# Performance work log

Hardware: AMD Instinct MI355X
Metric: run time of the kernel (lower is better)

Reference implementation:

```python
import math
import jax, jax.numpy as jnp
from jax import lax
import numpy as np

D_MODEL = 2048
BATCH = 1
SEQ = 8192
DEPTH = 4

BRANCH_WIDTH = 1024
N_BRANCH = 3
DIL_PAIRS = ((128, 1), (512, 4), (2048, 16))
N_DIL_GROUPS = 3
A_HEADS = 8
A_HEAD_DIM = 128
HY_BANDS = 16
HY_EMB_DIM = 1 + 2 * HY_BANDS
HY_FFN = 64
HY_ORDER = 2
HY_SHORT = 3
HY_TARGET = 1e-2
HY_FAST_PCT = 0.3
HY_SLOW_PCT = 1.5
C_HEADS = 8
C_QK_DIM = 64
C_V_DIM = 128
Q_BLOCK = 128
N_BUCKETS = 32
REL_MAX_DIST = 1024
N_BIAS_HEADS = N_DIL_GROUPS * A_HEADS + C_HEADS
NORM_EPS = 1e-6
NEG = -1e30

A_QKV_COLS = N_DIL_GROUPS * 3 * A_HEADS * A_HEAD_DIM
B_IN_COLS = (HY_ORDER + 1) * BRANCH_WIDTH
C_QKV_COLS = 2 * 2 * C_HEADS * C_QK_DIM + C_HEADS * C_V_DIM
MERGE_COLS = N_BRANCH * D_MODEL
COL_SIZES = (A_QKV_COLS, BRANCH_WIDTH, B_IN_COLS, BRANCH_WIDTH, C_QKV_COLS, BRANCH_WIDTH, MERGE_COLS)
IN_COLS = int(sum(COL_SIZES))
SPLITS = [int(s) for s in np.cumsum(COL_SIZES)[:-1]]


def rms_norm(x, g):
    xf = x.astype(jnp.float32)
    y = xf * lax.rsqrt(jnp.mean(xf * xf, axis=-1, keepdims=True) + NORM_EPS)
    return (y * g.astype(jnp.float32)).astype(x.dtype)


def t5_bucket(rel):
    nb = N_BUCKETS // 2
    max_exact = nb // 2
    ret = (rel > 0).astype(jnp.int32) * nb
    n = jnp.abs(rel)
    nf = jnp.maximum(n, 1).astype(jnp.float32)
    large = max_exact + (jnp.log(nf / max_exact) / math.log(REL_MAX_DIST / max_exact) * (nb - max_exact)).astype(jnp.int32)
    large = jnp.minimum(large, nb - 1)
    return ret + jnp.where(n < max_exact, n, large)


def dilated_group(q, k, v, bias_tab, dil, reach):
    B, S, H, hd = q.shape
    n = S // dil
    blk = reach
    nb = -(-n // blk)
    n_pad = nb * blk

    def split_res(t):
        return t.reshape(B, n, dil, H, hd).transpose(0, 2, 3, 1, 4)

    qs, ks, vs = split_res(q), split_res(k), split_res(v)
    qb = jnp.pad(qs, ((0, 0), (0, 0), (0, 0), (0, n_pad - n), (0, 0))).reshape(B, dil, H, nb, blk, hd)

    def band(t):
        tp = jnp.pad(t, ((0, 0), (0, 0), (0, 0), (blk, n_pad - n + blk), (0, 0)))
        tb = tp.reshape(B, dil, H, nb + 2, blk, hd)
        return jnp.concatenate([tb[:, :, :, :-2], tb[:, :, :, 1:-1], tb[:, :, :, 2:]], axis=4)

    kb, vb = band(ks), band(vs)
    t_idx = jnp.arange(blk)[:, None]
    u_idx = jnp.arange(3 * blk)[None, :]
    rel = u_idx - blk - t_idx
    m_k = jnp.arange(nb)[:, None, None] * blk - blk + u_idx
    valid = (jnp.abs(rel) <= reach)[None] & (m_k >= 0) & (m_k < n)
    bias = bias_tab[t5_bucket(rel * dil)].astype(jnp.float32).transpose(2, 0, 1)
    scale = 1.0 / math.sqrt(hd)
    logits = jnp.einsum('bdhnqc,bdhnkc->bdhnqk', qb, kb, preferred_element_type=jnp.float32) * scale
    logits = jnp.where(valid[None, None, None], logits + bias[None, None, :, None], NEG)
    lse = jax.nn.logsumexp(logits, axis=-1)
    p = jnp.exp(logits - lse[..., None])
    o = jnp.einsum('bdhnqk,bdhnkc->bdhnqc', p.astype(v.dtype), vb)
    o = o.reshape(B, dil, H, n_pad, hd)[:, :, :, :n].transpose(0, 3, 1, 2, 4).reshape(B, S, H, hd)
    lse = lse.reshape(B, dil, H, n_pad)[..., :n].transpose(0, 3, 1, 2).reshape(B, S, H)
    return o, lse


def diff_attention(q, k, v, lam, bias_tab):
    B, S, H, _, dq = q.shape
    nqb = S // Q_BLOCK
    qb = q.reshape(B, nqb, Q_BLOCK, H, 2, dq).transpose(1, 0, 2, 3, 4, 5)
    kpos = jnp.arange(S)
    scale = 1.0 / math.sqrt(dq)

    def one_block(args):
        qblk, bi = args
        qpos = bi * Q_BLOCK + jnp.arange(Q_BLOCK)
        bias = bias_tab[t5_bucket(kpos[None, :] - qpos[:, None])].astype(jnp.float32).transpose(2, 0, 1)
        logits = jnp.einsum('bqhcd,bkhcd->bhcqk', qblk, k, preferred_element_type=jnp.float32) * scale
        p = jax.nn.softmax(logits + bias[None, :, None], axis=-1)
        a = p[:, :, 0] - lam * p[:, :, 1]
        return jnp.einsum('bhqk,bkhd->bqhd', a.astype(v.dtype), v)

    o = lax.map(one_block, (qb, jnp.arange(nqb)))
    return o.transpose(1, 0, 2, 3, 4).reshape(B, S, H, v.shape[-1])


def short_conv(u, w):
    C = u.shape[-1]
    pad = HY_SHORT // 2
    return lax.conv_general_dilated(u, w[:, None, :].astype(u.dtype), window_strides=(1,), padding=((pad, pad),),
                                    dimension_numbers=('NWC', 'WIO', 'NWC'), feature_group_count=C)


def hyena_filters(L, w1, b1, freq, w2, b2, w3):
    f32 = jnp.float32
    t = jnp.linspace(0.0, 1.0, L, dtype=f32)[:, None]
    w = 2.0 * math.pi * jnp.arange(L, dtype=f32)[:, None] / L
    fb = jnp.linspace(1e-4, HY_BANDS - 1, HY_BANDS, dtype=f32)[None]
    z = jnp.concatenate([t, jnp.cos(fb * w), -jnp.sin(fb * w)], axis=-1)
    freq = freq.astype(f32)
    hid = jnp.sin(freq[0] * (z @ w1.astype(f32) + b1.astype(f32)))
    hid = jnp.sin(freq[1] * (hid @ w2.astype(f32) + b2.astype(f32)))
    h = (hid @ w3.astype(f32)).reshape(L, HY_ORDER, 2, BRANCH_WIDTH)
    max_decay = math.log(HY_TARGET) / HY_FAST_PCT
    min_decay = math.log(HY_TARGET) / HY_SLOW_PCT
    deltas = jnp.linspace(min_decay, max_decay, BRANCH_WIDTH, dtype=f32)
    decay = jnp.exp(-t * jnp.abs(deltas)[None])
    return h * decay[:, None, None, :]


def fft_conv(z, h):
    L = z.shape[1]
    n = 2 * L
    Z = jnp.fft.rfft(z, n=n, axis=1)
    Hf = jnp.fft.rfft(h, n=n, axis=0)
    return jnp.fft.irfft(Z * Hf[None], n=n, axis=1)[:, :L]


def bidir_long_conv(z, h_fwd, h_bwd, skip):
    zf = z.astype(jnp.float32)
    y = fft_conv(zf, h_fwd) + jnp.flip(fft_conv(jnp.flip(zf, 1), h_bwd), 1) + skip.astype(jnp.float32) * zf
    return y.astype(z.dtype)


def setup_inputs(seed: int = 0) -> dict:
    key = jax.random.key(seed)
    ks = jax.random.split(key, 20)
    f32 = jnp.float32
    nrm = lambda k, shape, s: jax.random.normal(k, shape, f32) * s
    return {
        "x": nrm(ks[0], (BATCH, SEQ, D_MODEL), 1.0),
        "norm_g": 1.0 + nrm(ks[1], (DEPTH, D_MODEL), 0.02),
        "final_g": 1.0 + nrm(ks[2], (D_MODEL,), 0.02),
        "w_in": nrm(ks[3], (DEPTH, D_MODEL, IN_COLS), D_MODEL ** -0.5),
        "merge_b": nrm(ks[4], (DEPTH, N_BRANCH, D_MODEL), 0.02),
        "rel_bias": nrm(ks[5], (N_BUCKETS, N_BIAS_HEADS), 0.2),
        "hy_conv": nrm(ks[6], (DEPTH, HY_SHORT, B_IN_COLS), HY_SHORT ** -0.5),
        "hy_w1": nrm(ks[7], (DEPTH, HY_EMB_DIM, HY_FFN), HY_EMB_DIM ** -0.5),
        "hy_b1": nrm(ks[8], (DEPTH, HY_FFN), 0.1),
        "hy_freq": 1.0 + nrm(ks[9], (DEPTH, 2, HY_FFN), 0.05),
        "hy_w2": nrm(ks[10], (DEPTH, HY_FFN, HY_FFN), HY_FFN ** -0.5),
        "hy_b2": nrm(ks[11], (DEPTH, HY_FFN), 0.1),
        "hy_w3": nrm(ks[12], (DEPTH, HY_FFN, HY_ORDER * 2 * BRANCH_WIDTH), 0.05 * HY_FFN ** -0.5),
        "hy_skip": nrm(ks[13], (DEPTH, HY_ORDER, BRANCH_WIDTH), 0.5),
        "diff_lam": nrm(ks[14], (DEPTH, 4, C_QK_DIM), 0.1),
        "diff_g": 1.0 + nrm(ks[15], (DEPTH, C_V_DIM), 0.02),
        "w_proj": nrm(ks[16], (DEPTH, N_BRANCH, BRANCH_WIDTH, D_MODEL), BRANCH_WIDTH ** -0.5),
        "w_out": nrm(ks[17], (DEPTH, D_MODEL, D_MODEL), D_MODEL ** -0.5),
    }


def reference(x, norm_g, final_g, w_in, merge_b, rel_bias, hy_conv, hy_w1, hy_b1, hy_freq, hy_w2, hy_b2, hy_w3,
              hy_skip, diff_lam, diff_g, w_proj, w_out):
    B, S, _ = x.shape
    W = BRANCH_WIDTH
    for l in range(DEPTH):
        h = rms_norm(x, norm_g[l])
        proj = h @ w_in[l]
        a_qkv, a_gate, b_in, b_gate, c_qkv, c_gate, merge = jnp.split(proj, SPLITS, axis=-1)

        a_qkv = a_qkv.reshape(B, S, N_DIL_GROUPS, 3, A_HEADS, A_HEAD_DIM)
        outs, lses = [], []
        for g, (win, dil) in enumerate(DIL_PAIRS):
            o_g, lse_g = dilated_group(a_qkv[:, :, g, 0], a_qkv[:, :, g, 1], a_qkv[:, :, g, 2],
                                       rel_bias[:, g * A_HEADS:(g + 1) * A_HEADS], dil, win // (2 * dil))
            outs.append(o_g)
            lses.append(lse_g)
        wts = jax.nn.softmax(jnp.stack(lses), axis=0)
        a_out = jnp.einsum('gbsh,gbshd->bshd', wts, jnp.stack(outs).astype(jnp.float32)).astype(x.dtype)
        a_out = a_out.reshape(B, S, W) * jax.nn.silu(a_gate)

        u = short_conv(b_in, hy_conv[l])
        v, x1, x2 = jnp.split(u, 3, axis=-1)
        filt = hyena_filters(S, hy_w1[l], hy_b1[l], hy_freq[l], hy_w2[l], hy_b2[l], hy_w3[l])
        z = v
        for o, gate in enumerate((x1, x2)):
            z = gate * bidir_long_conv(z, filt[:, o, 0], filt[:, o, 1], hy_skip[l, o])
        b_out = z * jax.nn.silu(b_gate)

        qk_w = 2 * C_HEADS * C_QK_DIM
        cq = c_qkv[..., :qk_w].reshape(B, S, C_HEADS, 2, C_QK_DIM)
        ck = c_qkv[..., qk_w:2 * qk_w].reshape(B, S, C_HEADS, 2, C_QK_DIM)
        cv = c_qkv[..., 2 * qk_w:].reshape(B, S, C_HEADS, C_V_DIM)
        lam_init = 0.8 - 0.6 * math.exp(-0.3 * l)
        dl = diff_lam[l].astype(jnp.float32)
        lam = jnp.exp(jnp.sum(dl[0] * dl[1])) - jnp.exp(jnp.sum(dl[2] * dl[3])) + lam_init
        c_o = diff_attention(cq, ck, cv, lam, rel_bias[:, N_DIL_GROUPS * A_HEADS:])
        c_o = rms_norm(c_o, diff_g[l]) * (1.0 - lam_init)
        c_out = c_o.reshape(B, S, W) * jax.nn.silu(c_gate)

        branches = jnp.stack([a_out, b_out, c_out], axis=2)
        proj_b = jnp.einsum('bsnw,nwd->bsnd', branches, w_proj[l])
        gates = jax.nn.sigmoid(merge.reshape(B, S, N_BRANCH, D_MODEL) + merge_b[l])
        y = jnp.sum(gates * proj_b, axis=2)
        x = x + y @ w_out[l]
    return rms_norm(x, final_g)
```

## Files before the change

kernel.hip:

```cpp
#include <hip/hip_runtime.h>
#include <hip/hip_cooperative_groups.h>
#include <cstdio>
namespace cg = cooperative_groups;
#define DI __device__ __forceinline__
#define LAS __attribute__((address_space(3)))
typedef unsigned short bf16_t;
typedef short bf16x8 __attribute__((ext_vector_type(8)));
typedef short s16x4 __attribute__((ext_vector_type(4)));
typedef float f32x4 __attribute__((ext_vector_type(4)));
typedef float f32x16 __attribute__((ext_vector_type(16)));
typedef float f32x2 __attribute__((ext_vector_type(2)));
typedef float cf __attribute__((ext_vector_type(2)));
typedef __bf16 bf16x2n __attribute__((ext_vector_type(2)));
typedef unsigned u32x2 __attribute__((ext_vector_type(2)));
typedef unsigned u32x4 __attribute__((ext_vector_type(4)));

DI unsigned pk2(float lo, float hi) { f32x2 v = {lo, hi}; return __builtin_bit_cast(unsigned, __builtin_convertvector(v, bf16x2n)); }
DI float bflo(unsigned u) { return __uint_as_float(u << 16); }
DI float bfhi(unsigned u) { return __uint_as_float(u & 0xffff0000u); }
DI float silu_f(float x) { return x / (1.0f + __expf(-x)); }
DI float sigm_f(float x) { return 1.0f / (1.0f + __expf(-x)); }

DI int tidx() { int t = threadIdx.x; asm volatile("" : "+v"(t)); return t; }

constexpr int S = 8192, D = 2048, NIN = 24576, DEPTH = 4;
constexpr int C_AGATE = 9216, C_BIN = 10240, C_BGATE = 13312, C_CQKV = 14336, C_CGATE = 17408, C_MERGE = 18432;
constexpr float LOG2E = 1.4426950408889634f;
constexpr int NTHR = 512, NWAVES = 8;
constexpr int LDS_MAIN = 143360, LDS_AUX = 16384, LDS_BYTES = LDS_MAIN + LDS_AUX;

constexpr size_t WS_WIN  = 0;
constexpr size_t WS_WPR  = WS_WIN  + (size_t)DEPTH * NIN * D * 2;
constexpr size_t WS_WOUT = WS_WPR  + (size_t)DEPTH * 3 * D * 1024 * 2;
constexpr size_t WS_SPEC = WS_WOUT + (size_t)DEPTH * D * D * 2;
constexpr size_t WS_HID2 = WS_SPEC + (size_t)DEPTH * 2 * 512 * 8208 * 16;
constexpr size_t WS_BIAS = WS_HID2 + (size_t)DEPTH * S * 64 * 4;
constexpr size_t WS_X    = WS_BIAS + 524288;
constexpr size_t WS_H    = WS_X    + (size_t)S * D * 4;
constexpr size_t WS_PROJ = WS_H    + (size_t)S * D * 2;
constexpr size_t WS_BINT = WS_PROJ + (size_t)S * NIN * 2;
constexpr size_t WS_VTA  = WS_BINT + (size_t)3072 * S * 4;
constexpr size_t WS_VTC  = WS_VTA  + (size_t)3 * 1024 * S * 2;
constexpr size_t WS_OA   = WS_VTC  + (size_t)1024 * S * 2;
constexpr size_t WS_LSEA = WS_OA   + (size_t)3 * S * 1024 * 4;
constexpr size_t WS_Z2T  = WS_LSEA + (size_t)3 * S * 8 * 4;
constexpr size_t WS_BR   = WS_Z2T  + (size_t)1024 * S * 4;
constexpr size_t WS_YF   = WS_BR   + (size_t)3 * S * 1024 * 2;
constexpr size_t WS_YB   = WS_YF   + (size_t)S * D * 4;
constexpr size_t WS_CTMP = WS_YB   + (size_t)S * D * 2;
constexpr size_t WS_BAR  = WS_CTMP + (size_t)S * 1024 * 4;
constexpr size_t WS_TT   = WS_BAR + 16384;
constexpr size_t WS_END  = WS_TT + (size_t)DEPTH * 4096 * S * 4;

struct Params {
    const float* in[18];
    float* out;
    unsigned char* ws;
    int ph_lo, ph_hi;
};
enum { I_X = 0, I_NORMG, I_FINALG, I_WIN, I_MERGEB, I_RELB, I_HYCONV, I_HYW1, I_HYB1, I_HYFREQ, I_HYW2, I_HYB2, I_HYW3, I_HYSKIP, I_DLAM, I_DG, I_WPROJ, I_WOUT };

namespace pg8 {
constexpr int BM = 256, BK = 64, HALF = 128, HTB = HALF * BK * 2, NXCD = 8, WGM = 8;
DI int lds_byte(int r, int c) { const int st = (r >> 4) * 2 + (c >> 5), rr = r & 15, cc = c & 31, ob = rr * 64 + cc * 2; return st * 1024 + (ob ^ (((ob >> 9) & 1) << 5)); }
DI void stage_rc(int b, int& R, int& C) { const int st = b / 1024, sb = b % 1024, swz = sb ^ (((sb >> 9) & 1) << 5); R = (st >> 1) * 16 + swz / 64; C = (st & 1) * 32 + (swz % 64) / 2; }
DI int perm32(int rho) { const int n = rho >> 4, i = rho & 15; return 8 * (i >> 2) + 4 * n + (i & 3); }
struct Unit { int pm, pn; };
struct Gemm { const bf16_t* A; const bf16_t* Bt; int M, N, K; };
struct StaticOrder {
    int nM, nN, nwg, G, c;
    DI void init(int M, int N, int G_, int c_) { nM = M / BM; nN = N / BM; nwg = nM * nN; G = G_; c = c_; }
    DI bool next(int i, Unit& u) const {
        const long L = (long)i * G + c; if (L >= nwg) return false;
        int wgid = (int)L; { const int q = nwg / NXCD, r = nwg % NXCD, xcd = wgid % NXCD, off = wgid / NXCD; wgid = (xcd < r ? xcd * (q + 1) : r * (q + 1) + (xcd - r) * q) + off; }
// ... 570 lines not shown
        hinv4(v[4 * m], v[4 * m + 1], v[4 * m + 2], v[4 * m + 3]);
    }
#pragma unroll
    for (int n = 0; n < 4; ++n) {
        const hc w1 = htwidc((float)(j + n * q) * (1.0f / M)), w2 = hcmul(w1, w1), w3 = hcmul(w2, w1);
        v[n + 4] = hcmul(v[n + 4], w1); v[n + 8] = hcmul(v[n + 8], w2); v[n + 12] = hcmul(v[n + 12], w3);
        hinv4(v[n], v[n + 4], v[n + 8], v[n + 12]);
    }
}
template <int LOGM, bool FWD> DI void h_r16_pass(LAS hc* X, int tid) {
    asm volatile("" : "+v"(tid));
    constexpr int M = 1 << LOGM, q = M >> 4;
#pragma unroll
    for (int t = tid; t < 1024; t += NTHR) {
        const int j = t & (q - 1), base = (t >> (LOGM - 4)) * M + j;
        constexpr int QP = (q >= 256) ? (q + (q >> 4) + (q >> 8)) : ((q == 16) ? 17 : 1);
        LAS hc* xp = X + XI(base);
        hc v[16];
#pragma unroll
        for (int n = 0; n < 16; ++n) v[n] = xp[n * QP];
        if (FWD) hfwd16<LOGM>(v, j); else hinv16<LOGM>(v, j);
#pragma unroll
        for (int n = 0; n < 16; ++n) xp[n * QP] = v[n];
    }
}
DI void fft_conv_h(LAS hc* X, const f32x4* spec, int tid) {
    hfwd_r4_pass<14>(X, tid); __syncthreads();
    h_r16_pass<12, true>(X, tid); __syncthreads();
    h_r16_pass<8, true>(X, tid); __syncthreads();
    h_r16_pass<4, true>(X, tid); __syncthreads();
#pragma unroll 8
    for (int r = 0; r < 16; ++r) {
        const int k = tid + NTHR * r; const int pp = rev4(k);
        const f32x4 sp = spec[k]; const cf P = (cf){sp[0], sp[1]} * 256.0f, Mq = (cf){sp[2], sp[3]} * 256.0f;
        const hc zh = X[XI(pp)]; const cf z = (cf){(float)zh.x, (float)zh.y};
        if (k == 0) { const cf y = cmul(z, P) + cmul((cf){z.x, -z.y}, Mq); X[XI(pp)] = (hc){(_Float16)y.x, (_Float16)y.y}; }
        else { const int pm = rev4(16384 - k); const hc zmh = X[XI(pm)]; const cf zm = (cf){(float)zmh.x, (float)zmh.y};
            const cf y = cmul(z, P) + cmul((cf){zm.x, -zm.y}, Mq);
            const cf t = cmul((cf){zm.x, -zm.y}, P) + cmul(z, Mq);
            X[XI(pp)] = (hc){(_Float16)y.x, (_Float16)y.y}; X[XI(pm)] = (hc){(_Float16)t.x, (_Float16)(-t.y)}; }
    }
    if (tid == 0) { const int pp = rev4(8192); const f32x4 sp = spec[8192]; const hc zh = X[XI(pp)]; const cf z = (cf){(float)zh.x, (float)zh.y};
        const cf y = (cmul(z, (cf){sp[0], sp[1]}) + cmul((cf){z.x, -z.y}, (cf){sp[2], sp[3]})) * 256.0f; X[XI(pp)] = (hc){(_Float16)y.x, (_Float16)y.y}; }
    __syncthreads();
    h_r16_pass<4, false>(X, tid); __syncthreads();
    h_r16_pass<8, false>(X, tid); __syncthreads();
    h_r16_pass<12, false>(X, tid); __syncthreads();
    hinv_r4_pass<14>(X, tid); __syncthreads();
}

DI void spectra_item(const Params& p, int item, LAS unsigned char* lds) {
    int tid = tidx(); asm volatile("" : "+v"(tid));
    const int l = item >> 10, o = (item >> 9) & 1, pr = item & 511, a = 2 * pr;
    LAS cf* X = (LAS cf*)lds; LAS float* aux = (LAS float*)(lds + LDS_MAIN);
    const float mind = -3.0701134573253943f, maxd = -15.350567286626972f;
    const float da = fabsf(mind + (float)a * ((maxd - mind) / 1023.0f)), db = fabsf(mind + (float)(a + 1) * ((maxd - mind) / 1023.0f));
    const float ska = p.in[I_HYSKIP][(l * 2 + o) * 1024 + a], skb = p.in[I_HYSKIP][(l * 2 + o) * 1024 + a + 1];
    const float* tf = (const float*)(p.ws + WS_TT) + ((size_t)l * 4096 + (o * 2 + 0) * 1024 + a) * S;
    const float* tb = (const float*)(p.ws + WS_TT) + ((size_t)l * 4096 + (o * 2 + 1) * 1024 + a) * S;
#pragma unroll 16
    for (int rr = 0; rr < 16; ++rr) {
        const int i = tid + NTHR * rr;
        const float ti = (float)i / 8191.0f; const float ea = __expf(-ti * da), eb = __expf(-ti * db);
        const float fa = tf[i] * ea, fb = tf[S + i] * eb, ba = tb[i] * ea, bb = tb[S + i] * eb;
        if (i == 0) { X[XI(0)] = (cf){fa + ba + ska, fb + bb + skb}; X[XI(8192)] = (cf){0.f, 0.f}; }
        else { X[XI(i)] = (cf){fa, fb}; X[XI(16384 - i)] = (cf){ba, bb}; }
    }
    __syncthreads();
    fft_forward(X, tid);
    f32x4* spec = (f32x4*)(p.ws + WS_SPEC) + (size_t)item * SPEC_STRIDE;
    const float sc = 0.5f / 16384.0f;
    for (int r = 0; r < 17; ++r) {
        const int k = tid + NTHR * r; if (k > 8192) break;
        const cf F = X[XI(rev4(k))], Fm = X[XI(rev4((16384 - k) & 16383))];
        const cf Fc = (cf){Fm.x, -Fm.y};
        const cf Ha = (F + Fc) * 0.5f, tt = (F - Fc) * 0.5f; const cf Hb = (cf){tt.y, -tt.x};
        const cf P = (Ha + Hb) * sc, Mq = (Ha - Hb) * sc;
        spec[k] = (f32x4){P.x, P.y, Mq.x, Mq.y};
    }
    __syncthreads();
}

DI float conv3(const float* row, int t, float w0, float w1, float w2) {
    const float c = row[t]; float pv = row[t > 0 ? t - 1 : 0], nx = row[t < S - 1 ? t + 1 : S - 1];
    pv = t > 0 ? pv : 0.f; nx = t < S - 1 ? nx : 0.f;
    return w0 * pv + w1 * c + w2 * nx;
}
DI void hyena_item(const Params& p, int l, int pr, LAS unsigned char* lds) {
    int tid = tidx(); asm volatile("" : "+v"(tid)); const int a = 2 * pr;
    LAS hc* X = (LAS hc*)lds;
    const float* bint = (const float*)(p.ws + WS_BINT);
    const float* cw = p.in[I_HYCONV] + (size_t)l * 3 * 3072;
    float w[3][2][3];
#pragma unroll
    for (int wh = 0; wh < 3; ++wh)
#pragma unroll
        for (int c = 0; c < 2; ++c)
#pragma unroll
            for (int k = 0; k < 3; ++k) w[wh][c][k] = cw[k * 3072 + wh * 1024 + a + c];
    const f32x4* spec = (const f32x4*)(p.ws + WS_SPEC);
    const hc hzero = (hc){(_Float16)0.f, (_Float16)0.f};
#pragma unroll 8
    for (int r = 0; r < 16; ++r) { const int t = tid + NTHR * r;
        const float va = conv3(bint + (size_t)a * S, t, w[0][0][0], w[0][0][1], w[0][0][2]), vb = conv3(bint + (size_t)(a + 1) * S, t, w[0][1][0], w[0][1][1], w[0][1][2]);
        X[XI(t)] = (hc){(_Float16)(va * 0.25f), (_Float16)(vb * 0.25f)};
        X[XI(t + 8192)] = hzero; }
    __syncthreads();
    fft_conv_h(X, spec + (size_t)((l * 2 + 0) * 512 + pr) * SPEC_STRIDE, tid);
#pragma unroll 8
    for (int r = 0; r < 16; ++r) { const int t = tid + NTHR * r; const hc y = X[XI(t)];
        const float za = (float)y.x * (1.0f / 64.0f) * conv3(bint + (size_t)(1024 + a) * S, t, w[1][0][0], w[1][0][1], w[1][0][2]);
        const float zb = (float)y.y * (1.0f / 64.0f) * conv3(bint + (size_t)(1024 + a + 1) * S, t, w[1][1][0], w[1][1][1], w[1][1][2]);
        X[XI(t)] = (hc){(_Float16)(za * 0.25f), (_Float16)(zb * 0.25f)};
        X[XI(t + 8192)] = hzero; }
    __syncthreads();
    fft_conv_h(X, spec + (size_t)((l * 2 + 1) * 512 + pr) * SPEC_STRIDE, tid);
    float* z2t = (float*)(p.ws + WS_Z2T);
#pragma unroll 8
    for (int r = 0; r < 16; ++r) { const int t = tid + NTHR * r; const hc y = X[XI(t)];
        z2t[(size_t)a * S + t] = (float)y.x * (1.0f / 64.0f) * conv3(bint + (size_t)(2048 + a) * S, t, w[2][0][0], w[2][0][1], w[2][0][2]);
        z2t[(size_t)(a + 1) * S + t] = (float)y.y * (1.0f / 64.0f) * conv3(bint + (size_t)(2048 + a + 1) * S, t, w[2][1][0], w[2][1][1], w[2][1][2]); }
    __syncthreads();
}
DI void phase_rmsnorm(const float* x, const float* g, bf16_t* hout, float* fout) {
    const int tid = tidx(), wave = tid >> 6, lane = tid & 63;
    for (int row = blockIdx.x * NWAVES + wave; row < S; row += gridDim.x * NWAVES) {
        const f32x4* xr = (const f32x4*)(x + (size_t)row * D) + lane;
// ... 52 lines not shown
    for (int ss = 0; ss < 2; ++ss) {
        const bf16x8 pf = pack8(s, ss);
#pragma unroll
        for (int db = 0; db < 4; ++db) {
            const bf16x8 vf = *(const LAS bf16x8*)(vb_ + (32 * db + r) * KROW + (16 * ss + 8 * hh) * 2);
            O[db] = MFMA32(vf, pf, O[db]);
        }
    }
}
DI void diff_flash(const bf16_t* proj, const bf16_t* vtc, int h, int c, int q0w, LAS unsigned char* lds, const LAS float* btab, f32x16 (&O)[4]) {
    int tid = tidx(); asm volatile("" : "+v"(tid)); const int lane = tid & 63, r = lane & 31, hh = lane >> 5;
    constexpr int NT = S / 64;
    bf16x8 qf[4];
    { const bf16_t* qp = proj + (size_t)(q0w + r) * NIN + C_CQKV + h * 128 + c * 64 + 8 * hh;
#pragma unroll
      for (int ks = 0; ks < 4; ++ks) qf[ks] = *(const bf16x8*)(qp + 16 * ks); }
#pragma unroll
    for (int db = 0; db < 4; ++db)
#pragma unroll
        for (int i = 0; i < 16; ++i) O[db][i] = 0.f;
    float m = -1e30f, lsum = 0.f;
    const float cs = 0.125f * LOG2E;
    const bf16_t* kg = proj + C_CQKV + 1024 + h * 128 + c * 64 + (size_t)(tid >> 3) * NIN + (tid & 7) * 8;
    const bf16_t* vg = vtc + (size_t)(h * 128 + (tid >> 3)) * S + (tid & 7) * 8;
    const int kst = (tid >> 3) * KROW + (tid & 7) * 16;
    LAS unsigned char* Kb = lds; LAS unsigned char* Vb = lds + 3 * KBUF;
    u32x4 kr = *(const u32x4*)kg, v0 = *(const u32x4*)vg, v1 = *(const u32x4*)(vg + (size_t)64 * S);
    __syncthreads();
    *(LAS u32x4*)(Kb + kst) = kr; *(LAS u32x4*)(Vb + kst) = v0; *(LAS u32x4*)(Vb + 64 * KROW + kst) = v1;
    kr = *(const u32x4*)(kg + (size_t)64 * NIN);
    *(LAS u32x4*)(Kb + KBUF + kst) = kr;
    __syncthreads();
    f32x16 sA, sB;
    qk_half(Kb, qf, r, hh, sA);
    int kc = 0, kn = KBUF, kw = 2 * KBUF;
#pragma unroll 1
    for (int t = 0; t < NT; ++t) {
        if (t + 2 < NT) kr = *(const u32x4*)(kg + (size_t)(t + 2) * 64 * NIN);
        if (t + 1 < NT) { v0 = *(const u32x4*)(vg + (t + 1) * 64); v1 = *(const u32x4*)(vg + (size_t)64 * S + (t + 1) * 64); }
        const LAS unsigned char* vb_ = Vb + (t & 1) * VBUF;
        qk_half(Kb + kc + 32 * KROW, qf, r, hh, sB);
        softmax_pv_half(sA, vb_, btab, t * 64, q0w, r, hh, cs, m, lsum, O);
        if (t + 1 < NT) qk_half(Kb + kn, qf, r, hh, sA);
        softmax_pv_half(sB, vb_ + 64, btab, t * 64 + 32, q0w, r, hh, cs, m, lsum, O);
        if (t + 2 < NT) *(LAS u32x4*)(Kb + kw + kst) = kr;
        if (t + 1 < NT) { LAS unsigned char* vn = Vb + ((t + 1) & 1) * VBUF; *(LAS u32x4*)(vn + kst) = v0; *(LAS u32x4*)(vn + 64 * KROW + kst) = v1; }
        __syncthreads();
        const int tmp = kc; kc = kn; kn = kw; kw = tmp;
    }
    const float lt = lsum + __shfl_xor(lsum, 32), inv = 1.0f / lt;
#pragma unroll
    for (int db = 0; db < 4; ++db) O[db] *= inv;
}
DI void diffattn_item(const Params& p, int l, int item, LAS unsigned char* lds) {
    int tid = tidx(); asm volatile("" : "+v"(tid)); const int wave = __builtin_amdgcn_readfirstlane(tid >> 6), lane = tid & 63, r = lane & 31, hh = lane >> 5;
    const int qt = item >> 3, h = item & 7, q0w = qt * 256 + wave * 32;
    LAS float* btab = (LAS float*)(lds + LDS_MAIN);
    const float* bias = (const float*)(p.ws + WS_BIAS) + (24 + h) * 2049;
    for (int i = tid; i < 2049; i += NTHR) btab[i] = bias[i];
    const float* dl = p.in[I_DLAM] + l * 256;
    float d01 = 0.f, d23 = 0.f;
    for (int i = 0; i < 64; ++i) { d01 += dl[i] * dl[64 + i]; d23 += dl[128 + i] * dl[192 + i]; }
    const float lam_init = 0.8f - 0.6f * expf(-0.3f * (float)l);
    const float lam = expf(d01) - expf(d23) + lam_init;
    const bf16_t* proj = (const bf16_t*)(p.ws + WS_PROJ); const bf16_t* vtc = (const bf16_t*)(p.ws + WS_VTC);
    f32x16 O0[4];
    const int q = q0w + r;
    float* ctmp = (float*)(p.ws + WS_CTMP) + (size_t)q * 1024 + h * 128 + 4 * hh;
    diff_flash(proj, vtc, h, 0, q0w, lds, btab, O0);
#pragma unroll
    for (int db = 0; db < 4; ++db)
#pragma unroll
        for (int i4 = 0; i4 < 4; ++i4) { f32x4 o = {O0[db][4 * i4], O0[db][4 * i4 + 1], O0[db][4 * i4 + 2], O0[db][4 * i4 + 3]}; *(f32x4*)(ctmp + 32 * db + 8 * i4) = o; }
    diff_flash(proj, vtc, h, 1, q0w, lds, btab, O0);
    float ss = 0.f;
#pragma unroll
    for (int db = 0; db < 4; ++db)
#pragma unroll
        for (int i4 = 0; i4 < 4; ++i4) { const f32x4 o0 = *(const f32x4*)(ctmp + 32 * db + 8 * i4);
#pragma unroll
            for (int e = 0; e < 4; ++e) { const float o = o0[e] - lam * O0[db][4 * i4 + e]; O0[db][4 * i4 + e] = o; ss += o * o; } }
    ss += __shfl_xor(ss, 32);
    const float rn = rsqrtf(ss * (1.0f / 128.0f) + 1e-6f) * (1.0f - lam_init);
    const float* dg = p.in[I_DG] + l * 128;
    bf16_t* cout = (bf16_t*)(p.ws + WS_BR) + (size_t)2 * S * 1024;
#pragma unroll
    for (int db = 0; db < 4; ++db)
#pragma unroll
        for (int i4 = 0; i4 < 4; ++i4) {
            const int d0 = 32 * db + 8 * i4 + 4 * hh;
            const f32x4 g4 = *(const f32x4*)(dg + d0);
            const u32x2 gt = *(const u32x2*)(proj + (size_t)q * NIN + C_CGATE + h * 128 + d0);
            const float y0 = O0[db][4 * i4 + 0] * rn * g4[0] * silu_f(bflo(gt[0])), y1 = O0[db][4 * i4 + 1] * rn * g4[1] * silu_f(bfhi(gt[0]));
            const float y2 = O0[db][4 * i4 + 2] * rn * g4[2] * silu_f(bflo(gt[1])), y3 = O0[db][4 * i4 + 3] * rn * g4[3] * silu_f(bfhi(gt[1]));
            u32x2 o = {pk2(y0, y1), pk2(y2, y3)};
            *(u32x2*)(cout + (size_t)q * 1024 + h * 128 + d0) = o;
        }
    __syncthreads();
}

DI void mixA_wave_item(const Params& p, int wi, int lane, const LAS float* tb) {
    asm volatile("" : "+v"(lane));
    const int g = wi >> 11, rem = wi & 2047, h = rem >> 8, qb = rem & 255;
    const int sh = 2 * g, n = S >> sh, nbq = 256 >> sh, res = qb / nbq, m0 = (qb % nbq) * 32;
    const int r = lane & 31, hh = lane >> 5;
    const bf16_t* proj = (const bf16_t*)(p.ws + WS_PROJ);
    const int qpos = ((m0 + r) << sh) + res;
    bf16x8 qf[8];
    { const bf16_t* qp = proj + (size_t)qpos * NIN + g * 3072 + h * 128 + 8 * hh;
#pragma unroll
      for (int ks = 0; ks < 8; ++ks) qf[ks] = *(const bf16x8*)(qp + 16 * ks); }
    f32x16 O[4];
#pragma unroll
    for (int db = 0; db < 4; ++db)
#pragma unroll
        for (int i = 0; i < 16; ++i) O[db][i] = 0.f;
    float m = -1e30f, lsum = 0.f;
    const float cs = 0.08838834764831845f * LOG2E;
    const LAS float* tbl = tb + 31 - r + 4 * hh;
    const bf16_t* vt = (const bf16_t*)(p.ws + WS_VTA) + (size_t)((g * 8 + h) * 128) * S + res * n;
    bf16x8 kf[8];
    { const int mk0r = m0 - 64; const int mk0 = (mk0r >= 0 && mk0r < n) ? mk0r : m0;
      const bf16_t* kp = proj + (size_t)(((mk0 + r) << sh) + res) * NIN + g * 3072 + 1024 + h * 128 + 8 * hh;
#pragma unroll
      for (int ks = 0; ks < 8; ++ks) kf[ks] = *(const bf16x8*)(kp + 16 * ks); }
#pragma unroll 1
    for (int kb = 0; kb < 5; ++kb) {
// ... 11 lines not shown
            }
        __builtin_amdgcn_sched_barrier(0);
        f32x16 s;
#pragma unroll
        for (int i = 0; i < 16; ++i) s[i] = 0.f;
#pragma unroll
        for (int ks = 0; ks < 8; ++ks) s = MFMA32(kf[ks], qf[ks], s);
        if (kb < 4) {
            const int nk0r = m0 - 64 + 32 * (kb + 1); const int nk0 = (nk0r >= 0 && nk0r < n) ? nk0r : m0;
            const bf16_t* kp = proj + (size_t)(((nk0 + r) << sh) + res) * NIN + g * 3072 + 1024 + h * 128 + 8 * hh;
#pragma unroll
            for (int ks = 0; ks < 8; ++ks) kf[ks] = *(const bf16x8*)(kp + 16 * ks);
        }
        __builtin_amdgcn_sched_barrier(0);
        float mx = -INFINITY;
#pragma unroll
        for (int i = 0; i < 16; ++i) { const int rel = mk0r + crow(i, hh) - (m0 + r); const bool valid = blk_ok && (rel <= 64) && (rel >= -64);
            const float bv = tbl[32 * kb + (i & 3) + 8 * (i >> 2)];
            const float v = valid ? (s[i] * cs + bv) : -INFINITY; s[i] = v; mx = fmaxf(mx, v); }
        mx = fmaxf(mx, __shfl_xor(mx, 32));
        const float mnew = fmaxf(m, mx), alpha = __builtin_amdgcn_exp2f(m - mnew);
        m = mnew;
        float rs = 0.f;
#pragma unroll
        for (int i = 0; i < 16; ++i) { s[i] = __builtin_amdgcn_exp2f(s[i] - mnew); rs += s[i]; }
        lsum = lsum * alpha + rs;
#pragma unroll
        for (int db = 0; db < 4; ++db) O[db] *= alpha;
#pragma unroll
        for (int sidx = 0; sidx < 2; ++sidx) {
            const bf16x8 pf = pack8(s, sidx);
#pragma unroll
            for (int db = 0; db < 4; ++db) O[db] = MFMA32(vfr[sidx][db], pf, O[db]);
        }
    }
    const float lt = lsum + __shfl_xor(lsum, 32), inv = 1.0f / lt;
    float* oa = (float*)(p.ws + WS_OA) + ((size_t)g * S + qpos) * 1024 + h * 128;
#pragma unroll
    for (int db = 0; db < 4; ++db)
#pragma unroll
        for (int i4 = 0; i4 < 4; ++i4) {
            const int d0 = 32 * db + 8 * i4 + 4 * hh;
            f32x4 o = {O[db][4 * i4] * inv, O[db][4 * i4 + 1] * inv, O[db][4 * i4 + 2] * inv, O[db][4 * i4 + 3] * inv};
            *(f32x4*)(oa + d0) = o;
        }
    if (hh == 0) ((float*)(p.ws + WS_LSEA))[((size_t)g * S + qpos) * 8 + h] = m + __log2f(lt);
}

DI void phase_post(const Params& p, LAS unsigned char* lds) {
    const int tid = tidx();
    const bf16_t* proj = (const bf16_t*)(p.ws + WS_PROJ);
    bf16_t* aout = (bf16_t*)(p.ws + WS_BR); bf16_t* bout = aout + (size_t)S * 1024;
    const float* oa = (const float*)(p.ws + WS_OA); const float* lse = (const float*)(p.ws + WS_LSEA);
    for (int idx = blockIdx.x * NTHR + tid; idx < S * 256; idx += gridDim.x * NTHR) {
        const int pos = idx >> 8, c4 = idx & 255, h = c4 >> 5, col = c4 * 4;
        const float l0 = lse[((size_t)0 * S + pos) * 8 + h], l1 = lse[((size_t)1 * S + pos) * 8 + h], l2 = lse[((size_t)2 * S + pos) * 8 + h];
        const float mx = fmaxf(l0, fmaxf(l1, l2));
        const float w0 = __builtin_amdgcn_exp2f(l0 - mx), w1 = __builtin_amdgcn_exp2f(l1 - mx), w2 = __builtin_amdgcn_exp2f(l2 - mx);
        const float inv = 1.0f / (w0 + w1 + w2);
        const f32x4 o0 = *(const f32x4*)(oa + ((size_t)0 * S + pos) * 1024 + col), o1 = *(const f32x4*)(oa + ((size_t)1 * S + pos) * 1024 + col), o2 = *(const f32x4*)(oa + ((size_t)2 * S + pos) * 1024 + col);
        const f32x4 o = (o0 * w0 + o1 * w1 + o2 * w2) * inv;
        const u32x2 gt = *(const u32x2*)(proj + (size_t)pos * NIN + C_AGATE + col);
        u32x2 ov = {pk2(o[0] * silu_f(bflo(gt[0])), o[1] * silu_f(bfhi(gt[0]))), pk2(o[2] * silu_f(bflo(gt[1])), o[3] * silu_f(bfhi(gt[1])))};
        *(u32x2*)(aout + (size_t)pos * 1024 + col) = ov;
    }
    LAS float* tile = (LAS float*)lds;
    const float* z2t = (const float*)(p.ws + WS_Z2T);
    for (int it = blockIdx.x; it < 128 * 16; it += gridDim.x) {
        const int t0 = (it >> 4) * 64, c0 = (it & 15) * 64;
        __syncthreads();
#pragma unroll
        for (int k = 0; k < 2; ++k) { const int e = tid + NTHR * k; const int ci = e >> 4, t4 = (e & 15) * 4;
            const f32x4 v = *(const f32x4*)(z2t + (size_t)(c0 + ci) * S + t0 + t4);
            tile[ci * 65 + t4] = v[0]; tile[ci * 65 + t4 + 1] = v[1]; tile[ci * 65 + t4 + 2] = v[2]; tile[ci * 65 + t4 + 3] = v[3]; }
        __syncthreads();
#pragma unroll
        for (int k = 0; k < 2; ++k) { const int e = tid + NTHR * k; const int ti = e >> 4, cc = (e & 15) * 4;
            const u32x2 gt = *(const u32x2*)(proj + (size_t)(t0 + ti) * NIN + C_BGATE + c0 + cc);
            const float y0 = tile[(cc + 0) * 65 + ti] * silu_f(bflo(gt[0])), y1 = tile[(cc + 1) * 65 + ti] * silu_f(bfhi(gt[0]));
            const float y2 = tile[(cc + 2) * 65 + ti] * silu_f(bflo(gt[1])), y3 = tile[(cc + 3) * 65 + ti] * silu_f(bfhi(gt[1]));
            u32x2 ov = {pk2(y0, y1), pk2(y2, y3)};
            *(u32x2*)(bout + (size_t)(t0 + ti) * 1024 + c0 + cc) = ov; }
    }
    __syncthreads();
}

#ifndef REP_GEMMIN
#define REP_GEMMIN 1
#endif
#ifndef REP_DIFF
#define REP_DIFF 1
#endif
#ifndef REP_HYENA
#define REP_HYENA 1
#endif
#ifndef REP_MIXA
#define REP_MIXA 1
#endif
#ifndef REP_PRO
#define REP_PRO 1
#endif
#ifndef REP_SPEC
#define REP_SPEC 1
#endif
#ifndef REP_MISC
#define REP_MISC 1
#endif
#ifndef REP_PROJ
#define REP_PROJ 1
#endif
constexpr int NPH = 3 + 6 * DEPTH + 1;
typedef const Params __attribute__((address_space(4)))* ParamsK;
DI Params ldp(ParamsK pc) {
    asm volatile("" : "+s"(pc));
    Params q;
#pragma unroll
    for (int i = 0; i < 18; ++i) q.in[i] = pc->in[i];
// ... 175 lines not shown
```

Measured before the change: 8.781 ms.

## Stage diff-attention K/V via direct LDS loads, fp16 spectra FFT, fast reciprocals

```diff
diff --git a/kernel.hip b/kernel.hip
--- a/kernel.hip
+++ b/kernel.hip
@@ -18,8 +18,8 @@
 DI unsigned pk2(float lo, float hi) { f32x2 v = {lo, hi}; return __builtin_bit_cast(unsigned, __builtin_convertvector(v, bf16x2n)); }
 DI float bflo(unsigned u) { return __uint_as_float(u << 16); }
 DI float bfhi(unsigned u) { return __uint_as_float(u & 0xffff0000u); }
-DI float silu_f(float x) { return x / (1.0f + __expf(-x)); }
-DI float sigm_f(float x) { return 1.0f / (1.0f + __expf(-x)); }
+DI float silu_f(float x) { return x * __builtin_amdgcn_rcpf(1.0f + __expf(-x)); }
+DI float sigm_f(float x) { return __builtin_amdgcn_rcpf(1.0f + __expf(-x)); }
 
 DI int tidx() { int t = threadIdx.x; asm volatile("" : "+v"(t)); return t; }
 
@@ -696,7 +696,7 @@
 DI void spectra_item(const Params& p, int item, LAS unsigned char* lds) {
     int tid = tidx(); asm volatile("" : "+v"(tid));
     const int l = item >> 10, o = (item >> 9) & 1, pr = item & 511, a = 2 * pr;
-    LAS cf* X = (LAS cf*)lds; LAS float* aux = (LAS float*)(lds + LDS_MAIN);
+    LAS hc* X = (LAS hc*)lds; LAS float* aux = (LAS float*)(lds + LDS_MAIN);
     const float mind = -3.0701134573253943f, maxd = -15.350567286626972f;
     const float da = fabsf(mind + (float)a * ((maxd - mind) / 1023.0f)), db = fabsf(mind + (float)(a + 1) * ((maxd - mind) / 1023.0f));
     const float ska = p.in[I_HYSKIP][(l * 2 + o) * 1024 + a], skb = p.in[I_HYSKIP][(l * 2 + o) * 1024 + a + 1];
@@ -707,16 +707,19 @@
         const int i = tid + NTHR * rr;
         const float ti = (float)i / 8191.0f; const float ea = __expf(-ti * da), eb = __expf(-ti * db);
         const float fa = tf[i] * ea, fb = tf[S + i] * eb, ba = tb[i] * ea, bb = tb[S + i] * eb;
-        if (i == 0) { X[XI(0)] = (cf){fa + ba + ska, fb + bb + skb}; X[XI(8192)] = (cf){0.f, 0.f}; }
-        else { X[XI(i)] = (cf){fa, fb}; X[XI(16384 - i)] = (cf){ba, bb}; }
-    }
-    __syncthreads();
-    fft_forward(X, tid);
+        if (i == 0) { X[XI(0)] = (hc){(_Float16)((fa + ba + ska) * 256.0f), (_Float16)((fb + bb + skb) * 256.0f)}; X[XI(8192)] = (hc){(_Float16)0.f, (_Float16)0.f}; }
+        else { X[XI(i)] = (hc){(_Float16)(fa * 256.0f), (_Float16)(fb * 256.0f)}; X[XI(16384 - i)] = (hc){(_Float16)(ba * 256.0f), (_Float16)(bb * 256.0f)}; }
+    }
+    __syncthreads();
+    hfwd_r4_pass<14>(X, tid); __syncthreads();
+    h_r16_pass<12, true>(X, tid); __syncthreads();
+    h_r16_pass<8, true>(X, tid); __syncthreads();
+    h_r16_pass<4, true>(X, tid); __syncthreads();
     f32x4* spec = (f32x4*)(p.ws + WS_SPEC) + (size_t)item * SPEC_STRIDE;
-    const float sc = 0.5f / 16384.0f;
+    const float sc = 0.5f / 16384.0f / 256.0f;
     for (int r = 0; r < 17; ++r) {
         const int k = tid + NTHR * r; if (k > 8192) break;
-        const cf F = X[XI(rev4(k))], Fm = X[XI(rev4((16384 - k) & 16383))];
+        const hc Fh = X[XI(rev4(k))], Fmh = X[XI(rev4((16384 - k) & 16383))]; const cf F = (cf){(float)Fh.x, (float)Fh.y}, Fm = (cf){(float)Fmh.x, (float)Fmh.y};
         const cf Fc = (cf){Fm.x, -Fm.y};
         const cf Ha = (F + Fc) * 0.5f, tt = (F - Fc) * 0.5f; const cf Hb = (cf){tt.y, -tt.x};
         const cf P = (Ha + Hb) * sc, Mq = (Ha - Hb) * sc;
@@ -875,6 +878,118 @@
 #pragma unroll
     for (int db = 0; db < 4; ++db) O[db] *= inv;
 }
+DI void softmax_half(f32x16& s, const LAS float* btab, int k0, int q0w, int r, int hh, float cs, float& m, float& lsum, f32x16 (&O)[4]) {
+    const int q = q0w + r;
+    const int relmin = k0 - q0w - 31, relmax = k0 + 31 - q0w;
+    float bc = 0.f, csx = cs;
+    if (relmin >= 1024 || relmax <= -1024) { bc = btab[relmin >= 1024 ? 2048 : 0]; }
+    else {
+        if (relmin >= -1024 && relmax <= 1024) {
+            const LAS float* bp = btab + (k0 - q + 1024 + 4 * hh);
+#pragma unroll
+            for (int i = 0; i < 16; ++i) s[i] = s[i] * cs + bp[(i & 3) + 8 * (i >> 2)];
+        } else {
+#pragma unroll
+            for (int i = 0; i < 16; ++i) { const int rel = k0 + crow(i, hh) - q; const int i0 = min(max(rel, -1024), 1024) + 1024; s[i] = s[i] * cs + btab[i0]; }
+        }
+        csx = 1.0f;
+    }
+    float mx = s[0];
+#pragma unroll
+    for (int i = 1; i < 16; ++i) mx = fmaxf(mx, s[i]);
+    mx = mx * csx + bc;
+    mx = fmaxf(mx, __shfl_xor(mx, 32));
+    if (__any(mx > m + 8.0f)) {
+        const float mnew = fmaxf(m, mx), alpha = __builtin_amdgcn_exp2f(m - mnew);
+        m = mnew; lsum *= alpha;
+#pragma unroll
+        for (int db = 0; db < 4; ++db) O[db] *= alpha;
+    }
+    const float c2 = bc - m;
+    float rs0 = 0.f, rs1 = 0.f;
+#pragma unroll
+    for (int i = 0; i < 16; i += 2) { s[i] = __builtin_amdgcn_exp2f(s[i] * csx + c2); s[i + 1] = __builtin_amdgcn_exp2f(s[i + 1] * csx + c2); rs0 += s[i]; rs1 += s[i + 1]; }
+    lsum += rs0 + rs1;
+}
+constexpr int K3BUF = 64 * 128, V3BUF = 128 * 128;
+DI void dstage_k(const bf16_t* kgl, LAS unsigned char* dst, int wave, int lane) {
+    const int row = 8 * wave + (lane >> 3), gseg = (lane & 7) ^ ((row >> 1) & 7);
+    __builtin_amdgcn_global_load_lds((const unsigned*)(kgl + (size_t)row * NIN + gseg * 8), (LAS unsigned*)(dst + wave * 1024), 16, 0, 0);
+}
+DI void dstage_v(const bf16_t* vgl, LAS unsigned char* dst, int wave, int lane) {
+#pragma unroll
+    for (int k = 0; k < 2; ++k) { const int ii = 2 * wave + k, row = 8 * ii + (lane >> 3), gseg = (lane & 7) ^ ((row >> 1) & 7);
+        __builtin_amdgcn_global_load_lds((const unsigned*)(vgl + (size_t)row * S + gseg * 8), (LAS unsigned*)(dst + ii * 1024), 16, 0, 0); }
+}
+DI void diff_flash2(const bf16_t* proj, const bf16_t* vtc, int h, int c, int q0w, LAS unsigned char* lds, const LAS float* btab, f32x16 (&O)[4]) {
+    int tid = tidx(); asm volatile("" : "+v"(tid)); const int lane = tid & 63, r = lane & 31, hh = lane >> 5, wave = __builtin_amdgcn_readfirstlane(tid >> 6);
+    constexpr int NT = S / 64;
+    bf16x8 qf[4];
+    { const bf16_t* qp = proj + (size_t)(q0w + r) * NIN + C_CQKV + h * 128 + c * 64 + 8 * hh;
+#pragma unroll
+      for (int ks = 0; ks < 4; ++ks) qf[ks] = *(const bf16x8*)(qp + 16 * ks); }
+#pragma unroll
+    for (int db = 0; db < 4; ++db)
+#pragma unroll
+        for (int i = 0; i < 16; ++i) O[db][i] = 0.f;
+    float m = -1e30f, lsum = 0.f;
+    const float cs = 0.125f * LOG2E;
+    const bf16_t* kg = proj + C_CQKV + 1024 + h * 128 + c * 64;
+    const bf16_t* vg = vtc + (size_t)(h * 128) * S;
+    LAS unsigned char* Kb = lds; LAS unsigned char* Vb = lds + 3 * K3BUF;
+    __syncthreads();
+    dstage_k(kg, Kb, wave, lane); dstage_v(vg, Vb, wave, lane); dstage_k(kg + (size_t)64 * NIN, Kb + K3BUF, wave, lane);
+    asm volatile("s_waitcnt vmcnt(0)" ::: "memory");
+    __syncthreads();
+    const int swz = (r >> 1) & 7, rowoff = r * 128;
+    int kso[4], vso[2];
+#pragma unroll
+    for (int ks = 0; ks < 4; ++ks) kso[ks] = rowoff + (((2 * ks + hh) ^ swz) << 4);
+    bf16x8 kf[4], vf[8];
+#pragma unroll
+    for (int ks = 0; ks < 4; ++ks) kf[ks] = *(const LAS bf16x8*)(Kb + kso[ks]);
+    int kc = 0, kn = K3BUF, kw = 2 * K3BUF;
+#pragma unroll 1
+    for (int t = 0; t < NT; ++t) {
+        if (t + 2 < NT) dstage_k(kg + (size_t)(t + 2) * 64 * NIN, Kb + kw, wave, lane);
+        if (t + 1 < NT) dstage_v(vg + (t + 1) * 64, Vb + ((t + 1) & 1) * V3BUF, wave, lane);
+        const LAS unsigned char* vb_ = Vb + (t & 1) * V3BUF;
+#pragma unroll
+        for (int half = 0; half < 2; ++half) {
+            f32x16 s;
+#pragma unroll
+            for (int i = 0; i < 16; ++i) s[i] = 0.f;
+#pragma unroll
+            for (int ks = 0; ks < 4; ++ks) s = MFMA32(kf[ks], qf[ks], s);
+#pragma unroll
+            for (int ss = 0; ss < 2; ++ss) { const int vs = rowoff + (((4 * half + 2 * ss + hh) ^ swz) << 4);
+#pragma unroll
+                for (int db = 0; db < 4; ++db) vf[ss * 4 + db] = *(const LAS bf16x8*)(vb_ + vs + (32 * db) * 128); }
+            __builtin_amdgcn_sched_barrier(0);
+            softmax_half(s, btab, t * 64 + 32 * half, q0w, r, hh, cs, m, lsum, O);
+            if (half == 0) {
+#pragma unroll
+                for (int ks = 0; ks < 4; ++ks) kf[ks] = *(const LAS bf16x8*)(Kb + kc + 32 * 128 + kso[ks]);
+            } else if (t + 1 < NT) {
+#pragma unroll
+                for (int ks = 0; ks < 4; ++ks) kf[ks] = *(const LAS bf16x8*)(Kb + kn + kso[ks]);
+            }
+            __builtin_amdgcn_sched_barrier(0);
+#pragma unroll
+            for (int ss = 0; ss < 2; ++ss) {
+                const bf16x8 pf = pack8(s, ss);
+#pragma unroll
+                for (int db = 0; db < 4; ++db) O[db] = MFMA32(vf[ss * 4 + db], pf, O[db]);
+            }
+        }
+        asm volatile("s_waitcnt vmcnt(0)" ::: "memory");
+        __syncthreads();
+        const int tmp = kc; kc = kn; kn = kw; kw = tmp;
+    }
+    const float lt = lsum + __shfl_xor(lsum, 32), inv = 1.0f / lt;
+#pragma unroll
+    for (int db = 0; db < 4; ++db) O[db] *= inv;
+}
 DI void diffattn_item(const Params& p, int l, int item, LAS unsigned char* lds) {
     int tid = tidx(); asm volatile("" : "+v"(tid)); const int wave = __builtin_amdgcn_readfirstlane(tid >> 6), lane = tid & 63, r = lane & 31, hh = lane >> 5;
     const int qt = item >> 3, h = item & 7, q0w = qt * 256 + wave * 32;
@@ -890,12 +1005,12 @@
     f32x16 O0[4];
     const int q = q0w + r;
     float* ctmp = (float*)(p.ws + WS_CTMP) + (size_t)q * 1024 + h * 128 + 4 * hh;
-    diff_flash(proj, vtc, h, 0, q0w, lds, btab, O0);
+    diff_flash2(proj, vtc, h, 0, q0w, lds, btab, O0);
 #pragma unroll
     for (int db = 0; db < 4; ++db)
 #pragma unroll
         for (int i4 = 0; i4 < 4; ++i4) { f32x4 o = {O0[db][4 * i4], O0[db][4 * i4 + 1], O0[db][4 * i4 + 2], O0[db][4 * i4 + 3]}; *(f32x4*)(ctmp + 32 * db + 8 * i4) = o; }
-    diff_flash(proj, vtc, h, 1, q0w, lds, btab, O0);
+    diff_flash2(proj, vtc, h, 1, q0w, lds, btab, O0);
     float ss = 0.f;
 #pragma unroll
     for (int db = 0; db < 4; ++db)
@@ -1013,17 +1128,21 @@
     const bf16_t* proj = (const bf16_t*)(p.ws + WS_PROJ);
     bf16_t* aout = (bf16_t*)(p.ws + WS_BR); bf16_t* bout = aout + (size_t)S * 1024;
     const float* oa = (const float*)(p.ws + WS_OA); const float* lse = (const float*)(p.ws + WS_LSEA);
-    for (int idx = blockIdx.x * NTHR + tid; idx < S * 256; idx += gridDim.x * NTHR) {
-        const int pos = idx >> 8, c4 = idx & 255, h = c4 >> 5, col = c4 * 4;
-        const float l0 = lse[((size_t)0 * S + pos) * 8 + h], l1 = lse[((size_t)1 * S + pos) * 8 + h], l2 = lse[((size_t)2 * S + pos) * 8 + h];
-        const float mx = fmaxf(l0, fmaxf(l1, l2));
-        const float w0 = __builtin_amdgcn_exp2f(l0 - mx), w1 = __builtin_amdgcn_exp2f(l1 - mx), w2 = __builtin_amdgcn_exp2f(l2 - mx);
-        const float inv = 1.0f / (w0 + w1 + w2);
-        const f32x4 o0 = *(const f32x4*)(oa + ((size_t)0 * S + pos) * 1024 + col), o1 = *(const f32x4*)(oa + ((size_t)1 * S + pos) * 1024 + col), o2 = *(const f32x4*)(oa + ((size_t)2 * S + pos) * 1024 + col);
-        const f32x4 o = (o0 * w0 + o1 * w1 + o2 * w2) * inv;
-        const u32x2 gt = *(const u32x2*)(proj + (size_t)pos * NIN + C_AGATE + col);
-        u32x2 ov = {pk2(o[0] * silu_f(bflo(gt[0])), o[1] * silu_f(bfhi(gt[0]))), pk2(o[2] * silu_f(bflo(gt[1])), o[3] * silu_f(bfhi(gt[1])))};
-        *(u32x2*)(aout + (size_t)pos * 1024 + col) = ov;
+    for (int idx0 = blockIdx.x * NTHR + tid; idx0 < S * 256; idx0 += 4 * gridDim.x * NTHR) {
+        float l0[4], l1[4], l2[4]; f32x4 o0[4], o1[4], o2[4]; u32x2 gt[4];
+#pragma unroll
+        for (int u = 0; u < 4; ++u) { const int idx = idx0 + u * gridDim.x * NTHR; const int pos = idx >> 8, c4 = idx & 255, h = c4 >> 5, col = c4 * 4;
+            l0[u] = lse[((size_t)0 * S + pos) * 8 + h]; l1[u] = lse[((size_t)1 * S + pos) * 8 + h]; l2[u] = lse[((size_t)2 * S + pos) * 8 + h];
+            o0[u] = *(const f32x4*)(oa + ((size_t)0 * S + pos) * 1024 + col); o1[u] = *(const f32x4*)(oa + ((size_t)1 * S + pos) * 1024 + col); o2[u] = *(const f32x4*)(oa + ((size_t)2 * S + pos) * 1024 + col);
+            gt[u] = *(const u32x2*)(proj + (size_t)pos * NIN + C_AGATE + col); }
+#pragma unroll
+        for (int u = 0; u < 4; ++u) { const int idx = idx0 + u * gridDim.x * NTHR; const int pos = idx >> 8, c4 = idx & 255, col = c4 * 4;
+            const float mx = fmaxf(l0[u], fmaxf(l1[u], l2[u]));
+            const float w0 = __builtin_amdgcn_exp2f(l0[u] - mx), w1 = __builtin_amdgcn_exp2f(l1[u] - mx), w2 = __builtin_amdgcn_exp2f(l2[u] - mx);
+            const float inv = __builtin_amdgcn_rcpf(w0 + w1 + w2);
+            const f32x4 o = (o0[u] * w0 + o1[u] * w1 + o2[u] * w2) * inv;
+            u32x2 ov = {pk2(o[0] * silu_f(bflo(gt[u][0])), o[1] * silu_f(bfhi(gt[u][0]))), pk2(o[2] * silu_f(bflo(gt[u][1])), o[3] * silu_f(bfhi(gt[u][1])))};
+            *(u32x2*)(aout + (size_t)pos * 1024 + col) = ov; }
     }
     LAS float* tile = (LAS float*)lds;
     const float* z2t = (const float*)(p.ws + WS_Z2T);
```

Measured after the change: 8.559 ms. -2.5%, faster.
